# Kernel tuning notes

Measured on AMD Instinct MI355X. Metric: run time of the kernel, lower is better.

Reference implementation:

```python
import jax, jax.numpy as jnp
from jax import lax
import numpy as np

D_MODEL = 1024
BATCH = 4
SEQ = 4096
DEPTH = 2

PLE_DIM = 256
R_HEADS = 4
R_DK = 64
R_DV = 128
R_CHUNK = 128
ROPE_BASE = 10000.0
M_HEADS = 4
M_DK = 64
M_DV = 128
M_CHUNK = 64
M_CONV = 4
AB_MIX = R_HEADS * R_DV + M_HEADS * M_DV
AB_SIZES = (R_HEADS * R_DK, R_HEADS * R_DK, R_HEADS * R_DV, R_HEADS * R_DV,
            M_HEADS * M_DK, M_HEADS * M_DK, M_HEADS * M_DV, M_HEADS * M_DV,
            M_HEADS, M_HEADS)
AB_COLS = sum(AB_SIZES)
N_HEADS = 16
N_KV_GROUPS = 2
HEAD_DIM = 64
CMP_BLOCK = 32
CMP_STRIDE = 16
CMP_HIDDEN = 256
SLC_BLOCK = 64
N_SELECT = 16
WINDOW = 512
Q_BLOCK = 128
NSA_SIZES = (N_HEADS * HEAD_DIM,) + (N_KV_GROUPS * HEAD_DIM,) * 6 + (N_HEADS * 3,)
NSA_COLS = sum(NSA_SIZES)
D_FF = 2816
FFN_CONV = 3

NEG = -1e30
BIG = 1e30
EPS = 1e-6


def rms_norm(x, g):
    xf = x.astype(jnp.float32)
    y = xf * lax.rsqrt(jnp.mean(xf * xf, axis=-1, keepdims=True) + EPS)
    return (y * g.astype(jnp.float32)).astype(x.dtype)


def split_cols(z, sizes):
    return jnp.split(z, np.cumsum(sizes)[:-1].tolist(), axis=-1)


def causal_dwconv(x, w, b):
    K = w.shape[0]
    T = x.shape[1]
    xp = jnp.pad(x, ((0, 0), (K - 1, 0), (0, 0)))
    y = b
    for j in range(K):
        y = y + xp[:, j:j + T] * w[j]
    return y


def to_chunks(x, L):
    B, T = x.shape[:2]
    x = x.reshape((B, T // L, L) + x.shape[2:])
    return jnp.moveaxis(x, (1, 2), (0, 3))


def from_chunks(y):
    y = jnp.moveaxis(y, (0, 3), (1, 2))
    return y.reshape((y.shape[0], y.shape[1] * y.shape[2]) + y.shape[3:])


def rotary(x, pos):
    half = x.shape[-1] // 2
    inv = ROPE_BASE ** (-jnp.arange(half, dtype=jnp.float32) / half)
    ang = pos[:, None] * inv[None, :]
    cos = jnp.cos(ang)[:, None, :]
    sin = jnp.sin(ang)[:, None, :]
    x1, x2 = x[..., :half], x[..., half:]
    return jnp.concatenate([x1 * cos - x2 * sin, x1 * sin + x2 * cos], axis=-1)


def retention_chunkwise(q, k, v):
    B, T, H, DK = q.shape
    DV = v.shape[-1]
    L = R_CHUNK
    log_g = jnp.log1p(-jnp.exp2(-5.0 - jnp.arange(H, dtype=jnp.float32)))
    idx = jnp.arange(L, dtype=jnp.float32)
    diff = idx[:, None] - idx[None, :]
    causal = diff >= 0
    dmask = jnp.where(causal, jnp.exp(jnp.where(causal, diff, 0.0)[None] * log_g[:, None, None]), 0.0)
    q_dec = jnp.exp((idx + 1.0)[None, :] * log_g[:, None])
    k_dec = jnp.exp((L - 1.0 - idx)[None, :] * log_g[:, None])
    c_dec = jnp.exp(L * log_g)

    def step(R, xs):
        qc, kc, vc = xs
        s = jnp.einsum('bhld,bhmd->bhlm', qc, kc) * dmask
        o = (jnp.einsum('bhlm,bhme->bhle', s, vc)
             + jnp.einsum('bhld,bhde->bhle', qc, R) * q_dec[..., None])
        R = c_dec[:, None, None] * R + jnp.einsum('bhmd,bhme->bhde', kc * k_dec[..., None], vc)
        return R, o

    R0 = jnp.zeros((B, H, DK, DV), jnp.float32)
    _, o = lax.scan(step, R0, (to_chunks(q, L), to_chunks(k, L), to_chunks(v, L)))
    return from_chunks(o)


def mlstm_chunkwise(q, k, v, ig, lf):
    B, T, H, DK = q.shape
    DV = v.shape[-1]
    L = M_CHUNK
    causal = jnp.tril(jnp.ones((L, L), dtype=bool))

    def step(carry, xs):
        C, n, m = carry
        qc, kc, vc, ic, fc = xs
        b = jnp.cumsum(fc, axis=-1)
        dlog = jnp.where(causal, b[..., :, None] - b[..., None, :] + ic[..., None, :], NEG)
        inter = b + m[..., None]
        m_t = jnp.maximum(inter, jnp.max(dlog, axis=-1))
        s = jnp.einsum('bhld,bhsd->bhls', qc, kc) * jnp.exp(dlog - m_t[..., None])
        w_inter = jnp.exp(inter - m_t)
        num = (jnp.einsum('bhls,bhse->bhle', s, vc)
               + w_inter[..., None] * jnp.einsum('bhld,bhde->bhle', qc, C))
        den = jnp.sum(s, axis=-1) + w_inter * jnp.einsum('bhld,bhd->bhl', qc, n)
        h = num / jnp.maximum(jnp.abs(den), jnp.exp(-m_t))[..., None]
        b_last = b[..., -1]
        wlog = b_last[..., None] - b + ic
        m_new = jnp.maximum(b_last + m, jnp.max(wlog, axis=-1))
        decay = jnp.exp(b_last + m - m_new)
        wk = kc * jnp.exp(wlog - m_new[..., None])[..., None]
        C = decay[..., None, None] * C + jnp.einsum('bhsd,bhse->bhde', wk, vc)
        n = decay[..., None] * n + jnp.sum(wk, axis=2)
        return (C, n, m_new), h

    init = (jnp.zeros((B, H, DK, DV), jnp.float32), jnp.zeros((B, H, DK), jnp.float32),
            jnp.zeros((B, H), jnp.float32))
    xs = (to_chunks(q, L), to_chunks(k, L), to_chunks(v, L), to_chunks(ig, L), to_chunks(lf, L))
    _, h = lax.scan(step, init, xs)
    return from_chunks(h)


def ab_mixer(h, w_in, conv_w, conv_b, ret_g, ig_b, fg_b, m_g, w_out):
    B, T, _ = h.shape
    z = (h @ w_in).astype(jnp.float32)
    rq, rk, rv, rg, mq, mk, mv, mo, mi, mf = split_cols(z, AB_SIZES)
    pos = jnp.arange(T, dtype=jnp.float32)
    rq = rotary(rq.reshape(B, T, R_HEADS, R_DK), pos)
    rk = rotary(rk.reshape(B, T, R_HEADS, R_DK), pos) * (R_DK ** -0.5)
    ret = retention_chunkwise(rq, rk, rv.reshape(B, T, R_HEADS, R_DV))
    ret = rms_norm(ret, ret_g.reshape(R_HEADS, R_DV)).reshape(B, T, -1) * jax.nn.silu(rg)
    mqk = jax.nn.silu(causal_dwconv(jnp.concatenate([mq, mk], axis=-1), conv_w, conv_b))
    mq, mk = jnp.split(mqk, 2, axis=-1)
    hm = mlstm_chunkwise(mq.reshape(B, T, M_HEADS, M_DK) * (M_DK ** -0.5),
                         mk.reshape(B, T, M_HEADS, M_DK),
                         mv.reshape(B, T, M_HEADS, M_DV),
                         mi + ig_b,
                         jax.nn.log_sigmoid(mf + fg_b))
    mlstm = jax.nn.sigmoid(mo) * rms_norm(hm, m_g.reshape(M_HEADS, M_DV)).reshape(B, T, -1)
    y = jnp.concatenate([ret, mlstm], axis=-1) @ w_out
    return y.astype(h.dtype)


def nsa_mixer(h, w_in, q_g, k_g, pos_k, pos_v, w1k, w2k, w1v, w2v, gate_b, w_out):
    B, T, _ = h.shape
    G, HG, HD = N_KV_GROUPS, N_HEADS // N_KV_GROUPS, HEAD_DIM
    z = (h @ w_in).astype(jnp.float32)
    q, kc, vc, ks, vs, kw, vw, gt = split_cols(z, NSA_SIZES)
    q = rms_norm(q.reshape(B, T, G, HG, HD), q_g).transpose(0, 2, 3, 1, 4)

    def kv(t):
        return t.reshape(B, T, G, HD)

    nc = (T - CMP_BLOCK) // CMP_STRIDE + 1
    c_start = jnp.arange(nc) * CMP_STRIDE
    cidx = c_start[:, None] + jnp.arange(CMP_BLOCK)[None, :]

    def compress(t, pos, w1, w2):
        blk = kv(t)[:, cidx] + pos[:, None, :]
        blk = blk.transpose(0, 3, 1, 2, 4).reshape(B, G, nc, CMP_BLOCK * HD)
        return jax.nn.gelu(blk @ w1) @ w2

    kc = rms_norm(compress(kc, pos_k, w1k, w2k), k_g[0])
    vc = compress(vc, pos_v, w1v, w2v)
    ks = rms_norm(kv(ks), k_g[1]).transpose(0, 2, 1, 3)
    vs = kv(vs).transpose(0, 2, 1, 3)
    kw = rms_norm(kv(kw), k_g[2]).transpose(0, 2, 1, 3)
    vw = kv(vw).transpose(0, 2, 1, 3)
    ns = T // SLC_BLOCK
    n_sel = min(N_SELECT, ns)
    ks_blk = ks.reshape(B, G, ns, SLC_BLOCK, HD)
    vs_blk = vs.reshape(B, G, ns, SLC_BLOCK, HD)
    pad = ((0, 0), (0, 0), (WINDOW, 0), (0, 0))
    kw_pad = jnp.pad(kw, pad)
    vw_pad = jnp.pad(vw, pad)
    gates = jax.nn.sigmoid(gt.reshape(B, T, G, HG, 3) + gate_b.reshape(G, HG, 3)).transpose(0, 2, 3, 1, 4)
    cmp_end = c_start + CMP_BLOCK - 1
    sj = jnp.arange(ns)
    overlap = ((c_start[:, None] < (sj[None, :] + 1) * SLC_BLOCK)
               & (c_start[:, None] + CMP_BLOCK > sj[None, :] * SLC_BLOCK)).astype(jnp.float32)
    scale = HD ** -0.5
    bi = jnp.arange(B)[:, None, None, None]
    gi = jnp.arange(G)[None, :, None, None]

    def query_block(qb):
        t0 = qb * Q_BLOCK
        tpos = t0 + jnp.arange(Q_BLOCK)
        qq = lax.dynamic_slice_in_dim(q, t0, Q_BLOCK, axis=3)
        s = jnp.einsum('bghqd,bgnd->bghqn', qq, kc) * scale
        cvalid = cmp_end[None, :] <= tpos[:, None]
        p_c = jnp.where(cvalid, jax.nn.softmax(jnp.where(cvalid, s, NEG), axis=-1), 0.0)
        o_cmp = jnp.einsum('bghqn,bgnd->bghqd', p_c, vc)
        imp = jnp.einsum('bghqn,ns->bgqs', p_c, overlap)
        cur = tpos // SLC_BLOCK
        forced = (sj[None, :] == 0) | (sj[None, :] == cur[:, None]) | (sj[None, :] == cur[:, None] - 1)
        bvalid = sj[None, :] <= cur[:, None]
        score = jnp.where(forced, BIG, jnp.where(bvalid, imp, NEG))
        _, sel = lax.top_k(score, n_sel)
        kg = ks_blk[bi, gi, sel]
        vg = vs_blk[bi, gi, sel]
        kpos = sel[..., None] * SLC_BLOCK + jnp.arange(SLC_BLOCK)
        smask = (kpos <= tpos[:, None, None])[:, :, None]
        s = jnp.einsum('bghqd,bgqnkd->bghqnk', qq, kg) * scale
        s = jnp.where(smask, s, NEG).reshape(B, G, HG, Q_BLOCK, n_sel * SLC_BLOCK)
        p_s = jax.nn.softmax(s, axis=-1).reshape(B, G, HG, Q_BLOCK, n_sel, SLC_BLOCK)
        o_slc = jnp.einsum('bghqnk,bgqnkd->bghqd', p_s, vg)
        kwb = lax.dynamic_slice_in_dim(kw_pad, t0, WINDOW + Q_BLOCK, axis=2)
        vwb = lax.dynamic_slice_in_dim(vw_pad, t0, WINDOW + Q_BLOCK, axis=2)
        wpos = t0 - WINDOW + jnp.arange(WINDOW + Q_BLOCK)
        wmask = ((wpos[None, :] <= tpos[:, None]) & (wpos[None, :] > tpos[:, None] - WINDOW)
                 & (wpos[None, :] >= 0))
        s = jnp.einsum('bghqd,bgkd->bghqk', qq, kwb) * scale
        p_w = jax.nn.softmax(jnp.where(wmask, s, NEG), axis=-1)
        o_win = jnp.einsum('bghqk,bgkd->bghqd', p_w, vwb)
        g = lax.dynamic_slice_in_dim(gates, t0, Q_BLOCK, axis=3)
        return g[..., 0:1] * o_cmp + g[..., 1:2] * o_slc + g[..., 2:3] * o_win

    o = lax.map(query_block, jnp.arange(T // Q_BLOCK))
    o = o.transpose(1, 0, 4, 2, 3, 5).reshape(B, T, N_HEADS * HD)
    return (o @ w_out).astype(h.dtype)


def conv_ffn(h, w_up, conv_w, conv_b, w_down):
    a, b = jnp.split(h @ w_up, 2, axis=-1)
    a = causal_dwconv(a, conv_w, conv_b)
    return (jax.nn.gelu(a) * b) @ w_down

# ... rest of the reference not shown
```

## Files before the change

### kernel.hip

```cpp
#include <hip/hip_runtime.h>
#include <hip/hip_cooperative_groups.h>
#include <cstdio>
#include <type_traits>
namespace cg = cooperative_groups;

#define DI __device__ __forceinline__
typedef unsigned short u16;
typedef unsigned long long u64;
typedef __attribute__((ext_vector_type(8))) short bf16x8;
typedef __attribute__((ext_vector_type(16))) float f32x16;
typedef __attribute__((ext_vector_type(4))) unsigned u32x4;
typedef __attribute__((ext_vector_type(2))) unsigned u32x2;
#define MFMA(a, b, c) __builtin_amdgcn_mfma_f32_32x32x16_bf16((a), (b), (c), 0, 0, 0)

#ifndef USE_CG
#define USE_CG 0
#endif
#if USE_CG
#define GSYNC() grid.sync()
#else
#define GSYNC() ctr_barrier((unsigned*)(P.ws + O_BAR) + 4096 - 64, bar_gen)
#endif
#ifndef RESTRICT
#define RESTRICT 0
// ... 801 lines not shown
            gemm_main<false>(acc, [&](int row) { return Ab + (size_t)row * lda; }, 1, Wt, K, n0, K, As, Bs);
            const size_t rbase = (size_t)(m0 + wm * 64 + 4 * hh) * 1024 + n0 + wn * 64 + r;
            float rv[2][2][16];
#pragma unroll
            for (int mi = 0; mi < 2; ++mi)
#pragma unroll
                for (int ni = 0; ni < 2; ++ni)
#pragma unroll
                    for (int i = 0; i < 16; ++i) rv[mi][ni][i] = resid[rbase + (size_t)(mi * 32 + (i & 3) + 8 * (i >> 2)) * 1024 + ni * 32];
            float sqv[2][16];
#pragma unroll
            for (int mi = 0; mi < 2; ++mi)
#pragma unroll
                for (int i = 0; i < 16; ++i) {
                    float sq = 0.f;
#pragma unroll
                    for (int ni = 0; ni < 2; ++ni) {
                        const size_t o = rbase + (size_t)(mi * 32 + (i & 3) + 8 * (i >> 2)) * 1024 + ni * 32;
                        const float hv = rv[mi][ni][i] + scale * acc[mi][ni][i];
                        P.out[o] = hv;
                        if (hb_out) hb_out[o] = f2bf(hv);
                        sq += hv * hv;
                    }
                    sqv[mi][i] = sq;
                }
            if (ss_out) {
#pragma unroll
                for (int mi = 0; mi < 2; ++mi)
#pragma unroll
                    for (int i = 0; i < 16; ++i) {
                        const float s = red32(sqv[mi][i]);
                        if (r == 0) atomicAdd(ss_out + (m0 + wm * 64 + mi * 32 + crow(i, hh)), ss_fix(s));
                    }
            }
        }
    };
    auto ffn_up_phase = [&](int li, const u16* hb, const u64* ss_in, u64* sse, bool do_ss) __attribute__((always_inline)) {
        const u16* Wt = (const u16*)(ws + O_WUP + li * SZ_WUP);
        const u16* Wp = (const u16*)(ws + O_WPLE + li * SZ_WPLE);
        u16* ACT = (u16*)(ws + O_ACT);
        u16* ERAW = (u16*)(ws + O_ERAW);
        const float* cw = P.ffn_conv_w + li * 3 * 2816;
        const float* cb = P.ffn_conv_b + li * 2816;
        const float* pin = P.p + (size_t)li * MT * 256;
        u16* SA = (u16*)smem;
        u16* SB = SA + 128 * 66;
        for (int pass = 0; pass < 2; ++pass)
        for (int tile = blk; tile < (pass ? tile_bound(128, 8) : tile_bound(132, 44)); tile += nblk) {
            f32x16 acc[2][2];
            int mt, nt; if (!tile_decode(tile, pass ? 128 : 132, pass ? 8 : 44, mt, nt)) continue;
            if (pass == 0) {
                const int b = mt / 33, jt = mt % 33, tok0 = jt * 126 - 2, n0 = nt * 128;
                const u16* Ab = hb + (size_t)b * 4096 * DM;
                gemm_main<false>(acc, [&](int row) { int tk = tok0 + row; tk = tk < 0 ? 0 : (tk > 4095 ? 4095 : tk); return Ab + (size_t)tk * DM; }, 1, Wt, 1024, n0, 1024, As, Bs);
                __syncthreads();
#pragma unroll
                for (int mi = 0; mi < 2; ++mi)
#pragma unroll
                    for (int i = 0; i < 16; ++i) {
                        const int rl = wm * 64 + mi * 32 + crow(i, hh);
                        const int tok = tok0 + rl;
                        const int tkc = tok < 0 ? 0 : (tok > 4095 ? 4095 : tok);
                        const float rs = ss_rstd(ss_in[b * 4096 + tkc]);
#pragma unroll
                        for (int ni = 0; ni < 2; ++ni) {
                            float v = acc[mi][ni][i] * rs;
                            if (tok < 0) v = 0.f;
                            (wn == 0 ? SA : SB)[rl * 66 + ni * 32 + r] = f2bf(v);
                        }
                    }
                __syncthreads();
                for (int e = tid; e < 126 * 64; e += 256) {
                    const int rl = 2 + (e >> 6), cl = e & 63, tok = tok0 + rl;
                    if (tok < 4096) {
                        const int f = nt * 64 + cl;
                        const float a = cb[f] + cw[f] * bf2f(SA[(rl - 2) * 66 + cl]) + cw[2816 + f] * bf2f(SA[(rl - 1) * 66 + cl]) + cw[5632 + f] * bf2f(SA[rl * 66 + cl]);
                        ACT[((size_t)b * 4096 + tok) * 2816 + f] = f2bf(gelu_tanh(a) * bf2f(SB[rl * 66 + cl]));
                    }
                }
            } else {
                const int m0 = mt * 128, n0 = nt * 128;
                const float* Ab = pin + (size_t)m0 * 256;
                gemm_main<true>(acc, [&](int row) { return Ab + (size_t)row * 256; }, 1, Wp, 256, n0, 256, As, Bs);
#pragma unroll
                for (int mi = 0; mi < 2; ++mi)
#pragma unroll
                    for (int i = 0; i < 16; ++i) {
                        const size_t row = m0 + wm * 64 + mi * 32 + crow(i, hh);
                        float sq = 0.f;
#pragma unroll
                        for (int ni = 0; ni < 2; ++ni) {
                            const int col = n0 + wn * 64 + ni * 32 + r;
                            const float v = acc[mi][ni][i];
                            ERAW[row * 1024 + col] = f2bf(v);
                            sq += v * v;
                        }
                        sq = red32(sq); if (do_ss && r == 0) atomicAdd(sse + row, ss_fix(sq));
                    }
            }
        }
    };
    auto gate_phase = [&](int li, const u16* hb, const u64* ss_in, const u64* sse, u16* hb_out, u64* ss_out, float scale) __attribute__((always_inline)) {
        const u16* Wt = (const u16*)(ws + O_WGATE + li * SZ_WGATE);
        const u16* ERAW = (const u16*)(ws + O_ERAW);
        const float* eg = P.ple_norm_g + li * 1024;
        for (int tile = blk; tile < tile_bound(128, 8); tile += nblk) {
            int mt, nt; if (!tile_decode(tile, 128, 8, mt, nt)) continue;
            const int m0 = mt * 128, n0 = nt * 128;
            f32x16 acc[2][2];
            const u16* Ab = hb + (size_t)m0 * DM;
            gemm_main<false>(acc, [&](int row) { return Ab + (size_t)row * DM; }, 1, Wt, 1024, n0, 1024, As, Bs);
            const size_t rbase = (size_t)(m0 + wm * 64 + 4 * hh) * 1024 + n0 + wn * 64 + r;
            float ov[2][2][16], ev[2][2][16], rsv[2][16], rev[2][16];
#pragma unroll
            for (int mi = 0; mi < 2; ++mi)
#pragma unroll
                for (int i = 0; i < 16; ++i) {
                    const int row = m0 + wm * 64 + mi * 32 + crow(i, hh);
                    rsv[mi][i] = ss_rstd(ss_in[row]);
                    rev[mi][i] = ss_rstd(sse[row]);
#pragma unroll
                    for (int ni = 0; ni < 2; ++ni) {
                        const size_t o = rbase + (size_t)(mi * 32 + (i & 3) + 8 * (i >> 2)) * 1024 + ni * 32;
                        ov[mi][ni][i] = P.out[o];
                        ev[mi][ni][i] = bf2f(ERAW[o]);
                    }
                }
            const float eg0 = eg[n0 + wn * 64 + r], eg1 = eg[n0 + wn * 64 + 32 + r];
            float sqv[2][16];
#pragma unroll
            for (int mi = 0; mi < 2; ++mi)
#pragma unroll
                for (int i = 0; i < 16; ++i) {
                    float sq = 0.f;
#pragma unroll
                    for (int ni = 0; ni < 2; ++ni) {
                        const size_t o = rbase + (size_t)(mi * 32 + (i & 3) + 8 * (i >> 2)) * 1024 + ni * 32;
                        const float gt = sigmoidf_(acc[mi][ni][i] * rsv[mi][i]);
                        const float e = ev[mi][ni][i] * rev[mi][i] * (ni ? eg1 : eg0);
                        const float hv = ov[mi][ni][i] + scale * gt * e;
                        P.out[o] = hv;
                        if (hb_out) hb_out[o] = f2bf(hv);
                        sq += hv * hv;
                    }
                    sqv[mi][i] = sq;
                }
            if (ss_out) {
#pragma unroll
                for (int mi = 0; mi < 2; ++mi)
#pragma unroll
                    for (int i = 0; i < 16; ++i) {
                        const float s = red32(sqv[mi][i]);
                        if (r == 0) atomicAdd(ss_out + (m0 + wm * 64 + mi * 32 + crow(i, hh)), ss_fix(s));
                    }
            }
        }
    };

    auto ph_6 = [&](bool dry) __attribute__((always_inline)) { if (!dry) resid_gemm(HB0, 1024, (const u16*)(ws + O_WABOUT), 1024, P.x, HB1, SS + 1 * MT, 1.f); else resid_gemm(HB0, 1024, (const u16*)(ws + O_WABOUT), 1024, P.out, (u16*)nullptr, (u64*)nullptr, 0.f); };
    auto ph_7 = [&](bool dry) __attribute__((always_inline)) { ffn_up_phase(0, HB1, SS + 1 * MT, SS + 6 * MT, !dry); };
    auto ph_8 = [&](bool dry) __attribute__((always_inline)) { if (!dry) resid_gemm((const u16*)(ws + O_ACT), 2816, (const u16*)(ws + O_WDOWN), 2816, P.out, HB0, SS + 2 * MT, 1.f); else resid_gemm((const u16*)(ws + O_ACT), 2816, (const u16*)(ws + O_WDOWN), 2816, P.out, (u16*)nullptr, (u64*)nullptr, 0.f); };
    auto ph_9 = [&](bool dry) __attribute__((always_inline)) { if (!dry) gate_phase(0, HB0, SS + 2 * MT, SS + 6 * MT, HB1, SS + 3 * MT, 1.f); else gate_phase(0, HB0, SS + 2 * MT, SS + 6 * MT, (u16*)nullptr, (u64*)nullptr, 0.f); };

    auto ph_10 = [&]() __attribute__((always_inline)) {
        const u16* Wt = (const u16*)(ws + O_WNSAIN);
        u16* QN = (u16*)(ws + O_QN); u16* KCVC = (u16*)(ws + O_KCVC); u16* KSN = (u16*)(ws + O_KSN); u16* KWN = (u16*)(ws + O_KWN);
        u16* VST = (u16*)(ws + O_VST); u16* VWT = (u16*)(ws + O_VWT); float* GT1 = (float*)(ws + O_GT1);
        const u64* ssin = SS + 3 * MT;
        for (int tile = blk; tile < tile_bound(128, 15); tile += nblk) {
            int mt, nt; if (!tile_decode(tile, 128, 15, mt, nt)) continue;
            const int m0 = mt * 128, n0 = nt * 128;
            f32x16 acc[2][2];
            const u16* Ab = HB1 + (size_t)m0 * DM;
            gemm_main<false>(acc, [&](int row) { return Ab + (size_t)row * DM; }, 1, Wt, 1024, n0, 1024, As, Bs);
            const int colw = n0 + wn * 64;
            float rsv[2][16];
#pragma unroll
            for (int mi = 0; mi < 2; ++mi)
#pragma unroll
                for (int i = 0; i < 16; ++i) rsv[mi][i] = ss_rstd(ssin[m0 + wm * 64 + mi * 32 + crow(i, hh)]);
#pragma unroll
            for (int mi = 0; mi < 2; ++mi) {
#pragma unroll
                for (int i4 = 0; i4 < 4; ++i4) {
                    float v0[4], v1[4];
                    const int rowb = m0 + wm * 64 + mi * 32 + 8 * i4 + 4 * hh;
#pragma unroll
                    for (int j = 0; j < 4; ++j) {
                        const float rs = rsv[mi][i4 * 4 + j];
                        v0[j] = acc[mi][0][i4 * 4 + j] * rs;
                        v1[j] = acc[mi][1][i4 * 4 + j] * rs;
                    }
                    const int bb = rowb >> 12, t = rowb & 4095;
                    if (nt < 8 || nt == 10 || nt == 12) {
                        const float* gn = (nt < 8) ? P.nsa_q_norm_g : (nt == 10 ? P.nsa_k_norm_g + 64 : P.nsa_k_norm_g + 128);
                        const float g0 = gn[r], g1 = gn[32 + r];
                        const float sc = (nt < 8) ? 0.125f * 1.4426950408889634f : 1.f;
#pragma unroll
                        for (int j = 0; j < 4; ++j) {
                            const float ss = red32(v0[j] * v0[j] + v1[j] * v1[j]);
                            const float rn = rsqrtf(ss * (1.f / 64.f) + EPS) * sc;
                            const u16 y0 = f2bf(v0[j] * rn * g0), y1 = f2bf(v1[j] * rn * g1);
                            if (nt < 8) { QN[(size_t)(rowb + j) * 1024 + colw + r] = y0; QN[(size_t)(rowb + j) * 1024 + colw + 32 + r] = y1; }
                            else {
                                u16* dst = (nt == 10) ? KSN : KWN;
                                dst[(size_t)(rowb + j) * 128 + wn * 64 + r] = y0; dst[(size_t)(rowb + j) * 128 + wn * 64 + 32 + r] = y1;
                            }
                        }
                    } else if (nt == 8 || nt == 9) {
                        const int cc = (nt - 8) * 128 + wn * 64;
#pragma unroll
                        for (int j = 0; j < 4; ++j) {
                            KCVC[(size_t)(rowb + j) * 256 + cc + r] = f2bf(v0[j]);
                            KCVC[(size_t)(rowb + j) * 256 + cc + 32 + r] = f2bf(v1[j]);
                        }
                    } else if (nt == 11 || nt == 13) {
                        u16* dst = (nt == 11) ? VST : VWT;
                        u32x2 o0 = {pk2(v0[0], v0[1]), pk2(v0[2], v0[3])}, o1 = {pk2(v1[0], v1[1]), pk2(v1[2], v1[3])};
                        *(u32x2*)(dst + ((size_t)(bb * 128 + wn * 64 + r)) * 4096 + t) = o0;
                        *(u32x2*)(dst + ((size_t)(bb * 128 + wn * 64 + 32 + r)) * 4096 + t) = o1;
                    } else {
                        if (wn == 0) {
#pragma unroll
                            for (int j = 0; j < 4; ++j) {
                                GT1[(size_t)(rowb + j) * 48 + r] = sigmoidf_(v0[j] + P.nsa_gate_b[r]);
                                if (r < 16) GT1[(size_t)(rowb + j) * 48 + 32 + r] = sigmoidf_(v1[j] + P.nsa_gate_b[32 + r]);
                            }
                        }
                    }
                }
            }
        }
    };

    auto ph_11 = [&]() __attribute__((always_inline)) {
        const u16* KCVC = (const u16*)(ws + O_KCVC);
        u16* HID = (u16*)(ws + O_HID);
        const float* B1 = (const float*)(ws + O_BIAS1);
        for (int tile = RB(5, blk, nblk); tile < 64; tile += RS(5, nblk)) {
            const int kv = tile >> 5, mt = (tile >> 1) & 15, nt = tile & 1, m0 = mt * 128, n0 = nt * 128;
            const u16* Wt = (const u16*)(ws + (kv ? O_WC1V : O_WC1K));
            f32x16 acc[2][2];
            gemm_main<false>(acc, [&](int row) {
                int R = m0 + row; R = R > 2039 ? 2039 : R;
                const int bg = R / 255, n = R - bg * 255, b = bg >> 1, g = bg & 1;
                return KCVC + ((size_t)b * 4096 + 16 * n) * 256 + kv * 128 + g * 64;
            }, 4, Wt, 2048, n0, 2048, As, Bs);
#pragma unroll
            for (int mi = 0; mi < 2; ++mi)
#pragma unroll
                for (int i = 0; i < 16; ++i) {
                    const int R = m0 + wm * 64 + mi * 32 + crow(i, hh);
#pragma unroll
                    for (int ni = 0; ni < 2; ++ni) {
                        const int col = n0 + wn * 64 + ni * 32 + r;
                        if (R < 2040) HID[((size_t)kv * 2048 + R) * 256 + col] = f2bf(gelu_tanh(acc[mi][ni][i] + B1[kv * 256 + col]));
                    }
                }
        }
    };

    auto ph_12 = [&]() __attribute__((always_inline)) {
        const u16* HID = (const u16*)(ws + O_HID);
        u16* KCN = (u16*)(ws + O_KCN);
        u16* VCT = (u16*)(ws + O_VCT);
        for (int tile = RB(6, blk, nblk); tile < 32; tile += RS(6, nblk)) {
            const int kv = tile >> 4, mt = tile & 15, m0 = mt * 128;
            const u16* Wt = (const u16*)(ws + (kv ? O_WC2V : O_WC2K));
            const u16* Ab = HID + ((size_t)kv * 2048 + m0) * 256;
            f32x16 acc[2][2];
            gemm_main<false>(acc, [&](int row) { return Ab + (size_t)row * 256; }, 1, Wt, 256, 0, 256, As, Bs);
            if (wn == 0) {
#pragma unroll
                for (int mi = 0; mi < 2; ++mi)
#pragma unroll
                    for (int i = 0; i < 16; ++i) {
                        const int R = m0 + wm * 64 + mi * 32 + crow(i, hh);
                        const float v0 = acc[mi][0][i], v1 = acc[mi][1][i];
                        const float ss = red32(v0 * v0 + v1 * v1);
                        if (R < 2040) {
                            const int bg = R / 255, n = R - bg * 255;
                            if (kv == 0) {
                                const float rn = rsqrtf(ss * (1.f / 64.f) + EPS);
                                KCN[((size_t)bg * 256 + n) * 64 + r] = f2bf(v0 * rn * P.nsa_k_norm_g[r]);
                                KCN[((size_t)bg * 256 + n) * 64 + 32 + r] = f2bf(v1 * rn * P.nsa_k_norm_g[32 + r]);
                            } else {
                                VCT[((size_t)bg * 64 + r) * 256 + n] = f2bf(v0);
                                VCT[((size_t)bg * 64 + 32 + r) * 256 + n] = f2bf(v1);
                            }
                        }
                    }
            }
        }
        for (int u = gtid; u < 8 * 64; u += gsz) { KCN[((size_t)(u >> 6) * 256 + 255) * 64 + (u & 63)] = 0; VCT[((size_t)u) * 256 + 255] = 0; }
    };

    auto ph_13 = [&]() __attribute__((always_inline)) {
        const u16* QN = (const u16*)(ws + O_QN);
        const u16* KCN = (const u16*)(ws + O_KCN);
        const u16* VCT = (const u16*)(ws + O_VCT);
        const float* GT1 = (const float*)(ws + O_GT1);
        u16* OCMP = (u16*)(ws + O_OCMP);
        u64* SEL = (u64*)(ws + O_SEL);
        int rnd = 0;
        for (int it = blk; it < 512; it += nblk, ++rnd) {
            const int bg = it >> 6, qp = it & 63, hsel = wave & 1;
            const int qt = (((wave >> 1) ^ rnd) & 1) ? 127 - qp : qp;
            const int b = bg >> 1, g = bg & 1, tq = qt * 32, t = tq + r;
            const size_t row = (size_t)b * 4096 + t;
            const int nkt = (tq >> 9) + 1;
            u16* kl = (u16*)smem;
            u16* vl = kl + 256 * 72;
            __syncthreads();
#pragma unroll
            for (int c8 = 0; c8 < 8; ++c8) {
                const int c = tid + 256 * c8;
                *(u32x4*)(kl + (c >> 3) * 72 + (c & 7) * 8) = *(const u32x4*)(KCN + ((size_t)bg * 256 + (c >> 3)) * 64 + (c & 7) * 8);
                *(u32x4*)(vl + (c >> 5) * 264 + (c & 31) * 8) = *(const u32x4*)(VCT + ((size_t)bg * 64 + (c >> 5)) * 256 + (c & 31) * 8);
            }
            __syncthreads();
            f32x16 imp[2];
            imp[0] = zero16(); imp[1] = zero16();
            for (int hg = hsel * 4; hg < hsel * 4 + 4; ++hg) {
                const int head = g * 8 + hg;
                bf16x8 bq[4];
#pragma unroll
                for (int st = 0; st < 4; ++st) bq[st] = ld16(QN + row * 1024 + head * 64 + 16 * st + 8 * hh);
                float m = -1e30f, l = 0.f;
                for (int kt = 0; kt < nkt; ++kt) {
                    f32x16 s = zero16();
#pragma unroll
                    for (int st = 0; st < 4; ++st) s = MFMA(ld16(kl + (kt * 32 + r) * 72 + 16 * st + 8 * hh), bq[st], s);
                    float mx = -1e30f;
#pragma unroll
                    for (int i = 0; i < 16; ++i) {
                        const int n = kt * 32 + crow(i, hh);
                        if (16 * n + 31 > t) s[i] = -1e30f;
                        mx = fmaxf(mx, s[i]);
                    }
                    mx = fmaxf(mx, __shfl_xor(mx, 32));
                    const float mn = fmaxf(m, mx);
                    float ps = 0.f;
#pragma unroll
                    for (int i = 0; i < 16; ++i) ps += __builtin_amdgcn_exp2f(s[i] - mn);
                    l = l * __builtin_amdgcn_exp2f(m - mn) + ps;
                    m = mn;
                }
                l += __shfl_xor(l, 32);
                const float inv = (t >= 31) ? 1.f / l : 0.f;
                f32x16 ao[2];
                ao[0] = zero16(); ao[1] = zero16();
                for (int kt = 0; kt < nkt; ++kt) {
                    f32x16 s = zero16();
#pragma unroll
                    for (int st = 0; st < 4; ++st) s = MFMA(ld16(kl + (kt * 32 + r) * 72 + 16 * st + 8 * hh), bq[st], s);
#pragma unroll
                    for (int i = 0; i < 16; ++i) {
                        const int n = kt * 32 + crow(i, hh);
                        s[i] = (16 * n + 31 > t) ? 0.f : __builtin_amdgcn_exp2f(s[i] - m) * inv;
                    }
#pragma unroll
                    for (int s2 = 0; s2 < 2; ++s2) {
                        const bf16x8 pb = packp(s, s2);
#pragma unroll
                        for (int dt = 0; dt < 2; ++dt) {
                            const u16* vp = vl + (dt * 32 + r) * 264 + kt * 32 + 16 * s2 + 4 * hh;
                            ao[dt] = MFMA(ld8x2(vp, vp + 8), pb, ao[dt]);
                        }
#pragma unroll
                        for (int bt = 0; bt < 2; ++bt) {
                            const int sb = bt * 32 + r;
                            bf16x8 ov;
#pragma unroll
                            for (int j = 0; j < 8; ++j) {
                                const int n = kt * 32 + 16 * s2 + 8 * (j >> 2) + 4 * hh + (j & 3);
                                ov[j] = (n >= 4 * sb - 1 && n <= 4 * sb + 3) ? (short)0x3F80 : (short)0;
                            }
                            imp[bt] = MFMA(ov, pb, imp[bt]);
                        }
                    }
                }
                const float g0 = GT1[row * 48 + head * 3 + 0];
#pragma unroll
                for (int dt = 0; dt < 2; ++dt)
#pragma unroll
                    for (int i4 = 0; i4 < 4; ++i4) {
                        const int d = dt * 32 + 8 * i4 + 4 * hh;
                        u32x2 ov = {pk2(ao[dt][i4 * 4 + 0] * g0, ao[dt][i4 * 4 + 1] * g0), pk2(ao[dt][i4 * 4 + 2] * g0, ao[dt][i4 * 4 + 3] * g0)};
                        *(u32x2*)(OCMP + row * 1024 + head * 64 + d) = ov;
                    }
            }
            __syncthreads();
            {
                float* mine = (float*)smem + wave * (32 * 65);
#pragma unroll
                for (int bt = 0; bt < 2; ++bt)
#pragma unroll
                    for (int i = 0; i < 16; ++i) mine[r * 65 + bt * 32 + crow(i, hh)] = imp[bt][i];
            }
            __syncthreads();
            {
                const float* pa0 = (const float*)smem + (wave & 2) * (32 * 65);
                const float* pa1 = pa0 + 32 * 65;
                for (int q = hsel * 16; q < hsel * 16 + 16; ++q) {
                    const int cur = (tq + q) >> 6;
                    const float ip = pa0[q * 65 + lane] + pa1[q * 65 + lane];
                    const bool forced = (lane == 0) || (lane == cur) || (lane == cur - 1);
                    const float v = forced ? 1e30f : (lane <= cur ? ip : -1e30f);
                    int cnt = 0;
                    for (int sp = 0; sp < 64; ++sp) {
                        const float c = __shfl(v, sp);
                        cnt += ((c > v) || (c == v && sp < lane)) ? 1 : 0;
                    }
                    const u64 mask = __ballot(cnt < 16);
                    if (lane == 0) SEL[(size_t)bg * 4096 + tq + q] = mask;
                }
            }
        }
        __syncthreads();
    };

    auto ph_14 = [&]() __attribute__((always_inline)) {
        const u16* QN = (const u16*)(ws + O_QN);
        const u16* KSN = (const u16*)(ws + O_KSN); const u16* KWN = (const u16*)(ws + O_KWN);
        const u16* VST = (const u16*)(ws + O_VST); const u16* VWT = (const u16*)(ws + O_VWT);
        const float* GT1 = (const float*)(ws + O_GT1);
        const u16* OCMP = (const u16*)(ws + O_OCMP);
        const u64* SEL = (const u64*)(ws + O_SEL);
        u16* OBUF = (u16*)(ws + O_OBUF);
        constexpr int KST = 72, VSTR = 40, BUFEL = 32 * KST + 64 * VSTR;
        u16* stage = (u16*)smem;
        int* tl = (int*)(stage + 2 * BUFEL);
        for (int item = blk; item < 1024; item += nblk) {
            const int kk = item / nblk, v = item - kk * nblk;
            const int q0 = v & 127, bg = (nblk == 256) ? ((v >> 7) * 4 + kk) : (item >> 7);
            const int qt = (nblk == 256) ? ((kk & 1) ? 127 - q0 : q0) : (item & 127);
            const int b = bg >> 1, g = bg & 1, tq = qt * 32, t = tq + r;
            const size_t rowb = (size_t)b * 4096, row = rowb + t;
            const int h0 = g * 8 + wave * 2;
            bf16x8 bq[2][4];
#pragma unroll
            for (int hd = 0; hd < 2; ++hd)
#pragma unroll
                for (int st = 0; st < 4; ++st) bq[hd][st] = ld16(QN + row * 1024 + (h0 + hd) * 64 + 16 * st + 8 * hh);
            const u64 selm = SEL[(size_t)bg * 4096 + t];
            unsigned ulo = (unsigned)selm, uhi = (unsigned)(selm >> 32);
#pragma unroll
            for (int off = 1; off < 32; off <<= 1) { ulo |= __shfl_xor(ulo, off); uhi |= __shfl_xor(uhi, off); }
            const u64 uni = ((u64)uhi << 32) | ulo;
            __syncthreads();
            if (tid == 0) {
                int n = 0;
                for (int kt = (qt > 16 ? qt - 16 : 0); kt <= qt; ++kt) tl[n++] = kt | (1 << 16);
                const int jmax = (tq + 31) >> 6;
                for (int j = 0; j <= jmax; ++j)
                    if ((uni >> j) & 1ull) { tl[n++] = 2 * j; if ((2 * j + 1) * 32 <= tq + 31) tl[n++] = 2 * j + 1; }
                tl[159] = n;
            }
            __syncthreads();
            const int ntile = tl[159];
            u32x4 kr[3], vr[3];
            auto ldt = [&](u32x4& kreg, u32x4& vreg, int e) __attribute__((always_inline)) {
                const int kt = e & 0xffff, br = e >> 16;
                const u16* Kp = br ? KWN : KSN;
                const u16* Vp = br ? VWT : VST;
                kreg = *(const u32x4*)(Kp + (rowb + kt * 32 + (tid >> 3)) * 128 + g * 64 + (tid & 7) * 8);
                vreg = *(const u32x4*)(Vp + ((size_t)(b * 128 + g * 64 + (tid >> 2))) * 4096 + kt * 32 + (tid & 3) * 8);
            };
            auto stt = [&](const u32x4& kreg, const u32x4& vreg, int p) __attribute__((always_inline)) {
                u16* kb = stage + p * BUFEL;
                *(u32x4*)(kb + (tid >> 3) * KST + (tid & 7) * 8) = kreg;
                *(u32x4*)(kb + 32 * KST + (tid >> 2) * VSTR + (tid & 3) * 8) = vreg;
            };
            f32x16 res[2][2], ao[2][2];
#pragma unroll
            for (int hd = 0; hd < 2; ++hd)
#pragma unroll
                for (int dt = 0; dt < 2; ++dt) { res[hd][dt] = zero16(); ao[hd][dt] = zero16(); }
            float m[2] = {-1e30f, -1e30f}, l[2] = {0.f, 0.f};
            int curbr = 1;
            auto finalize = [&](int br) __attribute__((always_inline)) {
#pragma unroll
                for (int hd = 0; hd < 2; ++hd) {
                    const float lt = l[hd] + __shfl_xor(l[hd], 32);
                    const float gsc = GT1[row * 48 + (h0 + hd) * 3 + 1 + br] / lt;
#pragma unroll
                    for (int dt = 0; dt < 2; ++dt)
#pragma unroll
                        for (int i = 0; i < 16; ++i) { res[hd][dt][i] += ao[hd][dt][i] * gsc; ao[hd][dt][i] = 0.f; }
                    m[hd] = -1e30f; l[hd] = 0.f;
                }
            };
            ldt(kr[0], vr[0], tl[0]);
            if (1 < ntile) ldt(kr[1], vr[1], tl[1]);
            if (2 < ntile) ldt(kr[2], vr[2], tl[2]);
            stt(kr[0], vr[0], 0);
            if (3 < ntile) ldt(kr[0], vr[0], tl[3]);
            __syncthreads();
            for (int it0 = 0; it0 < ntile; it0 += 6) {
#pragma unroll
            for (int uu = 0; uu < 6; ++uu) {
                const int it = it0 + uu;
                if (it < ntile) {
                const int e = tl[it], kt = e & 0xffff, br = e >> 16, p = uu & 1;
                if (br != curbr) { finalize(curbr); curbr = br; }
                const u16* kb = stage + p * BUFEL;
                const u16* vb = kb + 32 * KST;
                f32x16 s[2];
                s[0] = zero16(); s[1] = zero16();
#pragma unroll
                for (int st = 0; st < 4; ++st) {
                    const bf16x8 a = *(const bf16x8*)(kb + r * KST + 16 * st + 8 * hh);
                    s[0] = MFMA(a, bq[0][st], s[0]);
                    s[1] = MFMA(a, bq[1][st], s[1]);
                }
                const bool bsel = br ? true : (((selm >> (kt >> 1)) & 1ull) != 0);
                const bool interior = (kt * 32 + 31 <= tq) && (!br || kt * 32 >= tq - 480);
                const bool needmask = !interior || (__ballot(!bsel) != 0ull);
                if (needmask) {
#pragma unroll
                    for (int i = 0; i < 16; ++i) {
                        const int pk = kt * 32 + crow(i, hh);
                        bool ok = bsel && (pk <= t);
                        if (br) ok = ok && (pk > t - 512);
                        if (!ok) { s[0][i] = -1e30f; s[1][i] = -1e30f; }
                    }
                }
#pragma unroll
                for (int hd = 0; hd < 2; ++hd) {
                    float mx = s[hd][0];
#pragma unroll
                    for (int i = 1; i < 16; ++i) mx = fmaxf(mx, s[hd][i]);
                    mx = fmaxf(mx, __shfl_xor(mx, 32));
                    const float mn = fmaxf(m[hd], mx);
                    const float alpha = __builtin_amdgcn_exp2f(m[hd] - mn);
                    m[hd] = mn;
                    float ps = 0.f;
#pragma unroll
                    for (int i = 0; i < 16; ++i) { s[hd][i] = __builtin_amdgcn_exp2f(s[hd][i] - mn); ps += s[hd][i]; }
                    l[hd] = l[hd] * alpha + ps;
#pragma unroll
                    for (int i = 0; i < 16; ++i) { ao[hd][0][i] *= alpha; ao[hd][1][i] *= alpha; }
                }
#pragma unroll
                for (int s2 = 0; s2 < 2; ++s2) {
                    const bf16x8 pb0 = packp(s[0], s2), pb1 = packp(s[1], s2);
#pragma unroll
                    for (int dt = 0; dt < 2; ++dt) {
                        const u16* vp = vb + (dt * 32 + r) * VSTR + 16 * s2 + 4 * hh;
                        const bf16x8 av = ld8x2(vp, vp + 8);
                        ao[0][dt] = MFMA(av, pb0, ao[0][dt]);
                        ao[1][dt] = MFMA(av, pb1, ao[1][dt]);
                    }
                }
                if (it + 1 < ntile) {
                    stt(kr[(uu + 1) % 3], vr[(uu + 1) % 3], p ^ 1);
                    if (it + 4 < ntile) ldt(kr[(uu + 1) % 3], vr[(uu + 1) % 3], tl[it + 4]);
                }
                __syncthreads();
                }
            }
            }
            finalize(curbr);
#pragma unroll
            for (int hd = 0; hd < 2; ++hd)
#pragma unroll
                for (int dt = 0; dt < 2; ++dt)
#pragma unroll
                    for (int i4 = 0; i4 < 4; ++i4) {
                        const int d = dt * 32 + 8 * i4 + 4 * hh;
                        const u32x2 oc = *(const u32x2*)(OCMP + row * 1024 + (h0 + hd) * 64 + d);
                        u32x2 ov = {pk2(res[hd][dt][i4 * 4 + 0] + bflo(oc.x), res[hd][dt][i4 * 4 + 1] + bfhi(oc.x)),
                                    pk2(res[hd][dt][i4 * 4 + 2] + bflo(oc.y), res[hd][dt][i4 * 4 + 3] + bfhi(oc.y))};
                        *(u32x2*)(OBUF + row * 1024 + (h0 + hd) * 64 + d) = ov;
                    }
        }
        __syncthreads();
    };

    auto ph_15 = [&](bool dry) __attribute__((always_inline)) { if (!dry) resid_gemm((const u16*)(ws + O_OBUF), 1024, (const u16*)(ws + O_WNSAOUT), 1024, P.out, HB0, SS + 4 * MT, 1.f); else resid_gemm((const u16*)(ws + O_OBUF), 1024, (const u16*)(ws + O_WNSAOUT), 1024, P.out, (u16*)nullptr, (u64*)nullptr, 0.f); };
    auto ph_16 = [&](bool dry) __attribute__((always_inline)) { ffn_up_phase(1, HB0, SS + 4 * MT, SS + 7 * MT, !dry); };
    auto ph_17 = [&](bool dry) __attribute__((always_inline)) { if (!dry) resid_gemm((const u16*)(ws + O_ACT), 2816, (const u16*)(ws + O_WDOWN + SZ_WDOWN), 2816, P.out, HB1, SS + 5 * MT, 1.f); else resid_gemm((const u16*)(ws + O_ACT), 2816, (const u16*)(ws + O_WDOWN + SZ_WDOWN), 2816, P.out, (u16*)nullptr, (u64*)nullptr, 0.f); };
    auto ph_18 = [&](bool dry) __attribute__((always_inline)) { gate_phase(1, HB1, SS + 5 * MT, SS + 7 * MT, (u16*)nullptr, (u64*)nullptr, dry ? 0.f : 1.f); };
#define RUNA(k) do { if (PH(k)) ph_##k(); GSYNC(); if ((DUPMASK >> (k)) & 1) { ph_##k(); GSYNC(); } } while (0)
#define RUNB(k) do { if (PH(k)) ph_##k(false); GSYNC(); if ((DUPMASK >> (k)) & 1) { ph_##k(true); GSYNC(); } } while (0)
    RUNA(0); RUNA(1); RUNA(2); RUNA(3); RUNA(4); RUNA(5);
    RUNB(6); RUNB(7); RUNB(8); RUNB(9);
    RUNA(10); RUNA(11); RUNA(12); RUNA(13); RUNA(14);
    RUNB(15); RUNB(16); RUNB(17);
    if (PH(18)) ph_18(false);
    if ((DUPMASK >> 18) & 1) { GSYNC(); ph_18(true); }
}

extern "C" void kernel_launch(void* const* d_in, const int* in_sizes, int n_in, void* d_out, int out_size, void* d_ws, size_t ws_size, hipStream_t stream) {
    static int grid_blocks = 0;
    if (grid_blocks == 0) {
        if (n_in != 32 || out_size != MT * DM || ws_size < WS_NEED) {
            fprintf(stderr, "kernel_launch: unexpected problem (n_in %d, out %d, ws %zu)\n", n_in, out_size, ws_size);
            grid_blocks = -1;
            return;
        }
        int dev = 0, cus = 0, per_cu = 0;
        (void)hipGetDevice(&dev);
        (void)hipDeviceGetAttribute(&cus, hipDeviceAttributeMultiprocessorCount, dev);
        (void)hipOccupancyMaxActiveBlocksPerMultiprocessor(&per_cu, fwd_megakernel, 256, 0);
        if (per_cu < 1) per_cu = 1;
        if (per_cu > 1) per_cu = 1;
        grid_blocks = cus * per_cu;
    }
    if (grid_blocks < 0) return;
    Params p{};
    const float** pp = (const float**)&p;
    for (int i = 0; i < 32; ++i) pp[i] = (const float*)d_in[i];
    p.out = (float*)d_out;
    p.ws = (char*)d_ws;
    (void)hipMemsetAsync((char*)d_ws + O_BAR, 0, 16384, stream);
    void* args[] = {&p};
    hipError_t e = hipLaunchCooperativeKernel((void*)fwd_megakernel, dim3(grid_blocks), dim3(256), args, 0, stream);
    if (e != hipSuccess) fprintf(stderr, "cooperative launch failed: %s (grid %d)\n", hipGetErrorString(e), grid_blocks);
}
```

Measured before the change: 3.897 ms.

## Use static softmax bound from QK-norm gains; restructure top-k selection per wave

New measurement: 3.777 ms. 1.03x faster.

```diff
diff --git a/kernel.hip b/kernel.hip
--- a/kernel.hip
+++ b/kernel.hip
@@ -1127,11 +1127,10 @@
         const float* GT1 = (const float*)(ws + O_GT1);
         u16* OCMP = (u16*)(ws + O_OCMP);
         u64* SEL = (u64*)(ws + O_SEL);
-        int rnd = 0;
-        for (int it = blk; it < 512; it += nblk, ++rnd) {
-            const int bg = it >> 6, qp = it & 63, hsel = wave & 1;
-            const int qt = (((wave >> 1) ^ rnd) & 1) ? 127 - qp : qp;
-            const int b = bg >> 1, g = bg & 1, tq = qt * 32, t = tq + r;
+        float* sc_lds = (float*)smem + wave * (32 * 65);
+        for (int u0 = blk * 4; u0 < 1024; u0 += nblk * 4) {
+            const int u = u0 + wave;
+            const int qt = u & 127, bg = u >> 7, b = bg >> 1, g = bg & 1, tq = qt * 32, t = tq + r;
             const size_t row = (size_t)b * 4096 + t;
             const int nkt = (tq >> 9) + 1;
             u16* kl = (u16*)smem;
@@ -1146,7 +1145,7 @@
             __syncthreads();
             f32x16 imp[2];
             imp[0] = zero16(); imp[1] = zero16();
-            for (int hg = hsel * 4; hg < hsel * 4 + 4; ++hg) {
+            for (int hg = 0; hg < 8; ++hg) {
                 const int head = g * 8 + hg;
                 bf16x8 bq[4];
 #pragma unroll
@@ -1215,31 +1214,27 @@
                         *(u32x2*)(OCMP + row * 1024 + head * 64 + d) = ov;
                     }
             }
+            const int cur = t >> 6;
             __syncthreads();
-            {
-                float* mine = (float*)smem + wave * (32 * 65);
-#pragma unroll
-                for (int bt = 0; bt < 2; ++bt)
-#pragma unroll
-                    for (int i = 0; i < 16; ++i) mine[r * 65 + bt * 32 + crow(i, hh)] = imp[bt][i];
-            }
+#pragma unroll
+            for (int bt = 0; bt < 2; ++bt)
+#pragma unroll
+                for (int i = 0; i < 16; ++i) {
+                    const int sb = bt * 32 + crow(i, hh);
+                    const bool forced = (sb == 0) || (sb == cur) || (sb == cur - 1);
+                    const float sc = forced ? 1e30f : (sb <= cur ? imp[bt][i] : -1e30f);
+                    sc_lds[r * 65 + sb] = sc;
+                }
             __syncthreads();
-            {
-                const float* pa0 = (const float*)smem + (wave & 2) * (32 * 65);
-                const float* pa1 = pa0 + 32 * 65;
-                for (int q = hsel * 16; q < hsel * 16 + 16; ++q) {
-                    const int cur = (tq + q) >> 6;
-                    const float ip = pa0[q * 65 + lane] + pa1[q * 65 + lane];
-                    const bool forced = (lane == 0) || (lane == cur) || (lane == cur - 1);
-                    const float v = forced ? 1e30f : (lane <= cur ? ip : -1e30f);
-                    int cnt = 0;
-                    for (int sp = 0; sp < 64; ++sp) {
-                        const float c = __shfl(v, sp);
-                        cnt += ((c > v) || (c == v && sp < lane)) ? 1 : 0;
-                    }
-                    const u64 mask = __ballot(cnt < 16);
-                    if (lane == 0) SEL[(size_t)bg * 4096 + tq + q] = mask;
-                }
+            for (int q = 0; q < 32; ++q) {
+                const float v = sc_lds[q * 65 + lane];
+                int cnt = 0;
+                for (int sp = 0; sp < 64; ++sp) {
+                    const float c = __shfl(v, sp);
+                    cnt += ((c > v) || (c == v && sp < lane)) ? 1 : 0;
+                }
+                const u64 mask = __ballot(cnt < 16);
+                if (lane == 0) SEL[(size_t)bg * 4096 + tq + q] = mask;
             }
         }
         __syncthreads();
@@ -1254,6 +1249,14 @@
         const u64* SEL = (const u64*)(ws + O_SEL);
         u16* OBUF = (u16*)(ws + O_OBUF);
         constexpr int KST = 72, VSTR = 40, BUFEL = 32 * KST + 64 * VSTR;
+        float mbound;
+        {
+            float gq = fabsf(P.nsa_q_norm_g[lane]);
+            float gk = fmaxf(fabsf(P.nsa_k_norm_g[64 + lane]), fabsf(P.nsa_k_norm_g[128 + lane]));
+#pragma unroll
+            for (int off = 1; off < 64; off <<= 1) { gq = fmaxf(gq, __shfl_xor(gq, off)); gk = fmaxf(gk, __shfl_xor(gk, off)); }
+            mbound = 8.f * 1.4426950408889634f * gq * gk * 1.02f;
+        }
         u16* stage = (u16*)smem;
         int* tl = (int*)(stage + 2 * BUFEL);
         for (int item = blk; item < 1024; item += nblk) {
@@ -1302,7 +1305,7 @@
             for (int hd = 0; hd < 2; ++hd)
 #pragma unroll
                 for (int dt = 0; dt < 2; ++dt) { res[hd][dt] = zero16(); ao[hd][dt] = zero16(); }
-            float m[2] = {-1e30f, -1e30f}, l[2] = {0.f, 0.f};
+            float l[2] = {0.f, 0.f};
             int curbr = 1;
             auto finalize = [&](int br) __attribute__((always_inline)) {
 #pragma unroll
@@ -1313,7 +1316,7 @@
                     for (int dt = 0; dt < 2; ++dt)
 #pragma unroll
                         for (int i = 0; i < 16; ++i) { res[hd][dt][i] += ao[hd][dt][i] * gsc; ao[hd][dt][i] = 0.f; }
-                    m[hd] = -1e30f; l[hd] = 0.f;
+                    l[hd] = 0.f;
                 }
             };
             ldt(kr[0], vr[0], tl[0]);
@@ -1353,19 +1356,10 @@
                 }
 #pragma unroll
                 for (int hd = 0; hd < 2; ++hd) {
-                    float mx = s[hd][0];
-#pragma unroll
-                    for (int i = 1; i < 16; ++i) mx = fmaxf(mx, s[hd][i]);
-                    mx = fmaxf(mx, __shfl_xor(mx, 32));
-                    const float mn = fmaxf(m[hd], mx);
-                    const float alpha = __builtin_amdgcn_exp2f(m[hd] - mn);
-                    m[hd] = mn;
                     float ps = 0.f;
 #pragma unroll
-                    for (int i = 0; i < 16; ++i) { s[hd][i] = __builtin_amdgcn_exp2f(s[hd][i] - mn); ps += s[hd][i]; }
-                    l[hd] = l[hd] * alpha + ps;
-#pragma unroll
-                    for (int i = 0; i < 16; ++i) { ao[hd][0][i] *= alpha; ao[hd][1][i] *= alpha; }
+                    for (int i = 0; i < 16; ++i) { s[hd][i] = __builtin_amdgcn_exp2f(s[hd][i] - mbound); ps += s[hd][i]; }
+                    l[hd] += ps;
                 }
 #pragma unroll
                 for (int s2 = 0; s2 < 2; ++s2) {
```
